# Kernel tuning notes

Measured on AMD Instinct MI355X. Metric: run time of the kernel, lower is better.

## Reference

```python
"""Hybrid decoder layer stack: parallel MoBA block-sparse attention and differential attention branches
merged by per-channel sigmoid gates, a squared-ReLU MLP channel mixer, sandwich RMSNorm around every
sub-layer, and gated per-layer input embeddings.

Inputs:  x (BATCH, SEQ, D_MODEL) float32 residual stream; p (DEPTH, BATCH, SEQ, 256) float32 per-layer inputs;
         per-layer parameters stacked along a leading DEPTH axis.
Output:  (BATCH, SEQ, D_MODEL) residual stream after DEPTH layers.
"""
import math
import jax, jax.numpy as jnp
from jax import lax
import numpy as np

D_MODEL = 2048
BATCH = 2
SEQ = 16384
DEPTH = 1

HEAD_DIM = 128
MOBA_HEADS = D_MODEL // (2 * HEAD_DIM)
MOBA_BLOCK = 256
MOBA_TOPK = 3
MOBA_Q_CHUNK = 64
DIFF_HEADS = D_MODEL // (4 * HEAD_DIM)
DIFF_V_DIM = 2 * HEAD_DIM
DIFF_Q_BLOCK = 128
ROT_DIM = HEAD_DIM // 4
ROPE_THETA = 500000.0
D_FF = 4 * D_MODEL
PLE_DIM = 256
NORM_EPS = 1e-6
MOBA_WIDTH = MOBA_HEADS * HEAD_DIM
DIFF_QK_WIDTH = DIFF_HEADS * 2 * HEAD_DIM
DIFF_V_WIDTH = DIFF_HEADS * DIFF_V_DIM
IN_WIDTH = 3 * MOBA_WIDTH + 2 * DIFF_QK_WIDTH + DIFF_V_WIDTH + 2 * D_MODEL


F32 = jnp.float32


def rmsnorm(x, g):
    xf = x.astype(F32)
    y = xf * lax.rsqrt(jnp.mean(xf * xf, axis=-1, keepdims=True) + NORM_EPS)
    return (y * g.astype(F32)).astype(x.dtype)


def partial_rope(x, pos_f):
    half = ROT_DIM // 2
    inv_freq = 1.0 / (ROPE_THETA ** (jnp.arange(half, dtype=F32) * 2.0 / ROT_DIM))
    ang = pos_f[:, None] * inv_freq[None, :]
    cos, sin = jnp.cos(ang), jnp.sin(ang)
    xf = x.astype(F32)
    x1 = xf[..., :half]
    x2 = xf[..., half:ROT_DIM]
    out = jnp.concatenate([x1 * cos - x2 * sin, x2 * cos + x1 * sin, xf[..., ROT_DIM:]], axis=-1)
    return out.astype(x.dtype)


def moba_attention(q, k, v):
    B, H, S, Dh = q.shape
    nb = -(-S // MOBA_BLOCK)
    topk = min(MOBA_TOPK, nb)
    pad = nb * MOBA_BLOCK - S
    k_p = jnp.pad(k, ((0, 0), (0, 0), (0, pad), (0, 0)))
    v_p = jnp.pad(v, ((0, 0), (0, 0), (0, pad), (0, 0)))
    k_blk = k_p.reshape(B, H, nb, MOBA_BLOCK, Dh)
    v_blk = v_p.reshape(B, H, nb, MOBA_BLOCK, Dh)
    k_mean = jnp.mean(k_blk.astype(F32), axis=3)
    nc = S // MOBA_Q_CHUNK
    q_ch = jnp.moveaxis(q.reshape(B, H, nc, MOBA_Q_CHUNK, Dh), 2, 0)
    bi = jnp.arange(B)[:, None, None, None]
    hi = jnp.arange(H)[None, :, None, None]
    blk_ids = jnp.arange(nb)
    scale = Dh ** -0.5

    def chunk(args):
        ci, qc = args
        q_start = ci * MOBA_Q_CHUNK
        cur = q_start // MOBA_BLOCK
        gate = jnp.einsum('bhqd,bhnd->bhqn', qc.astype(F32), k_mean)
        gate = jnp.where(blk_ids < cur, gate, -jnp.inf)
        _, idx = lax.top_k(gate, topk)
        valid = idx < cur
        k_sel = k_blk[bi, hi, idx]
        v_sel = v_blk[bi, hi, idx]
        s_sel = jnp.einsum('bhqd,bhqjkd->bhqjk', qc, k_sel).astype(F32) * scale
        s_sel = jnp.where(valid[..., None], s_sel, -jnp.inf)
        s_sel = s_sel.reshape(B, H, MOBA_Q_CHUNK, topk * MOBA_BLOCK)
        own0 = cur * MOBA_BLOCK
        k_own = lax.dynamic_slice_in_dim(k_p, own0, MOBA_BLOCK, axis=2)
        v_own = lax.dynamic_slice_in_dim(v_p, own0, MOBA_BLOCK, axis=2)
        s_own = jnp.einsum('bhqd,bhkd->bhqk', qc, k_own).astype(F32) * scale
        q_pos = q_start + jnp.arange(MOBA_Q_CHUNK)
        k_pos = own0 + jnp.arange(MOBA_BLOCK)
        s_own = jnp.where(k_pos[None, :] <= q_pos[:, None], s_own, -jnp.inf)
        probs = jax.nn.softmax(jnp.concatenate([s_sel, s_own], axis=-1), axis=-1).astype(v.dtype)
        p_sel = probs[..., :topk * MOBA_BLOCK].reshape(B, H, MOBA_Q_CHUNK, topk, MOBA_BLOCK)
        p_own = probs[..., topk * MOBA_BLOCK:]
        return (jnp.einsum('bhqjk,bhqjkd->bhqd', p_sel, v_sel)
                + jnp.einsum('bhqk,bhkd->bhqd', p_own, v_own))

    out = lax.map(chunk, (jnp.arange(nc), q_ch))
    return jnp.moveaxis(out, 0, 2).reshape(B, H, S, Dh)


def diff_attention(q, k, v, lam, sub_g, lambda_init):
    B, H, _, S, Dh = q.shape
    nq = S // DIFF_Q_BLOCK
    q_bl = jnp.moveaxis(q.reshape(B, H, 2, nq, DIFF_Q_BLOCK, Dh), 3, 0)
    k_pos = jnp.arange(S)
    scale = Dh ** -0.5

    def block(args):
        bidx, qb = args
        s = jnp.einsum('bhcqd,bhckd->bhcqk', qb, k).astype(F32) * scale
        q_pos = bidx * DIFF_Q_BLOCK + jnp.arange(DIFF_Q_BLOCK)
        s = jnp.where(k_pos[None, :] <= q_pos[:, None], s, -jnp.inf)
        pr = jax.nn.softmax(s, axis=-1)
        attn = (pr[:, :, 0] - lam * pr[:, :, 1]).astype(v.dtype)
        return jnp.einsum('bhqk,bhkd->bhqd', attn, v)

    out = lax.map(block, (jnp.arange(nq), q_bl))
    out = jnp.moveaxis(out, 0, 2).reshape(B, H, S, DIFF_V_DIM)
    return (rmsnorm(out, sub_g) * (1.0 - lambda_init)).astype(v.dtype)


def setup_inputs(seed: int = 0) -> dict:
    key = jax.random.key(seed)
    ks = jax.random.split(key, 24)
    n = lambda k_, shape, s: jax.random.normal(k_, shape, F32) * s
    gain = lambda k_, dim: 1.0 + 0.02 * jax.random.normal(k_, (DEPTH, dim), F32)
    return {
        "x": n(ks[0], (BATCH, SEQ, D_MODEL), 1.0),
        "p": n(ks[1], (DEPTH, BATCH, SEQ, PLE_DIM), 1.0),
        "w_in": n(ks[2], (DEPTH, D_MODEL, IN_WIDTH), D_MODEL ** -0.5),
        "w_br_moba": n(ks[3], (DEPTH, MOBA_WIDTH, D_MODEL), MOBA_WIDTH ** -0.5),
        "w_br_diff": n(ks[4], (DEPTH, DIFF_V_WIDTH, D_MODEL), DIFF_V_WIDTH ** -0.5),
        "w_out": n(ks[5], (DEPTH, D_MODEL, D_MODEL), D_MODEL ** -0.5),
        "lambda_q1": n(ks[6], (DEPTH, HEAD_DIM), 0.1),
        "lambda_k1": n(ks[7], (DEPTH, HEAD_DIM), 0.1),
        "lambda_q2": n(ks[8], (DEPTH, HEAD_DIM), 0.1),
        "lambda_k2": n(ks[9], (DEPTH, HEAD_DIM), 0.1),
        "diff_subln_g": gain(ks[10], DIFF_V_DIM),
        "g_mix_pre": gain(ks[11], D_MODEL),
        "g_mix_post": gain(ks[12], D_MODEL),
        "w_up": n(ks[13], (DEPTH, D_MODEL, D_FF), D_MODEL ** -0.5),
        "w_down": n(ks[14], (DEPTH, D_FF, D_MODEL), D_FF ** -0.5),
        "g_mlp_pre": gain(ks[15], D_MODEL),
        "g_mlp_post": gain(ks[16], D_MODEL),
        "w_ple_proj": n(ks[17], (DEPTH, PLE_DIM, D_MODEL), PLE_DIM ** -0.5),
        "w_ple_gate": n(ks[18], (DEPTH, D_MODEL, D_MODEL), D_MODEL ** -0.5),
        "g_ple_pre": gain(ks[19], D_MODEL),
        "g_ple_post": gain(ks[20], D_MODEL),
    }


def reference(x, p, w_in, w_br_moba, w_br_diff, w_out, lambda_q1, lambda_k1, lambda_q2, lambda_k2,
              diff_subln_g, g_mix_pre, g_mix_post, w_up, w_down, g_mlp_pre, g_mlp_post,
              w_ple_proj, w_ple_gate, g_ple_pre, g_ple_post):
    B, S, _ = x.shape
    pos_f = jnp.arange(S, dtype=F32)
    widths = [MOBA_WIDTH, MOBA_WIDTH, MOBA_WIDTH, DIFF_QK_WIDTH, DIFF_QK_WIDTH, DIFF_V_WIDTH, D_MODEL]
    split_points = [int(v) for v in np.cumsum(widths)]
    h = x
    for i in range(DEPTH):
        lambda_init = 0.8 - 0.6 * math.exp(-0.3 * i)
        u = rmsnorm(h, g_mix_pre[i])
        proj = u @ w_in[i]
        qa, ka, va, qb, kb, vb, ga, gb = jnp.split(proj, split_points, axis=-1)
        to_heads = lambda t: t.reshape(B, S, MOBA_HEADS, HEAD_DIM).transpose(0, 2, 1, 3)
        qa = partial_rope(to_heads(qa), pos_f)
        ka = partial_rope(to_heads(ka), pos_f)
        va = to_heads(va)
        oa = moba_attention(qa, ka, va)
        to_sub = lambda t: t.reshape(B, S, DIFF_HEADS, 2, HEAD_DIM).transpose(0, 2, 3, 1, 4)
        qb = partial_rope(to_sub(qb), pos_f)
        kb = partial_rope(to_sub(kb), pos_f)
        vb = vb.reshape(B, S, DIFF_HEADS, DIFF_V_DIM).transpose(0, 2, 1, 3)
        lam = (jnp.exp(jnp.sum(lambda_q1[i].astype(F32) * lambda_k1[i].astype(F32)))
               - jnp.exp(jnp.sum(lambda_q2[i].astype(F32) * lambda_k2[i].astype(F32)))
               + lambda_init)
        ob = diff_attention(qb, kb, vb, lam, diff_subln_g[i], lambda_init)
        ya = oa.transpose(0, 2, 1, 3).reshape(B, S, MOBA_WIDTH) @ w_br_moba[i]
        yb = ob.transpose(0, 2, 1, 3).reshape(B, S, DIFF_V_WIDTH) @ w_br_diff[i]
        mixed = jax.nn.sigmoid(ga) * ya + jax.nn.sigmoid(gb) * yb
        h = h + rmsnorm(mixed @ w_out[i], g_mix_post[i])
        u2 = rmsnorm(h, g_mlp_pre[i])
        ff = jnp.square(jax.nn.relu(u2 @ w_up[i])) @ w_down[i]
        h = h + rmsnorm(ff, g_mlp_post[i])
        gate = jax.nn.sigmoid(rmsnorm(h, g_ple_pre[i]) @ w_ple_gate[i])
        e = (p[i] @ w_ple_proj[i]) * gate
        h = h + rmsnorm(e, g_ple_post[i])
    return h
```

## Files before the change

### kernel.hip

```cpp
#include <hip/hip_runtime.h>
#include <hip/hip_bf16.h>
#include <cstdio>
#include <cstdint>
#include <cmath>
namespace pg8 {
#define PG8_LAS __attribute__((address_space(3)))
typedef unsigned short bf16_t;
typedef short bf16x8 __attribute__((ext_vector_type(8)));
typedef float f32x4 __attribute__((ext_vector_type(4)));
typedef unsigned u32x4 __attribute__((ext_vector_type(4)));
constexpr int BM = 256, BK = 64, HALF = 128, HTB = HALF * BK * 2  , STAGE_BYTES = 8 * HTB, NXCD = 8, WGM = 8;

__host__ __device__ __forceinline__ int lds_byte(int r, int c) { const int st = (r >> 4) * 2 + (c >> 5), rr = r & 15, cc = c & 31, ob = rr * 64 + cc * 2; return st * 1024 + (ob ^ (((ob >> 9) & 1) << 5)); }
__host__ __device__ __forceinline__ void stage_rc(int b, int& R, int& C) { const int st = b / 1024, sb = b % 1024, swz = sb ^ (((sb >> 9) & 1) << 5); R = (st >> 1) * 16 + swz / 64; C = (st & 1) * 32 + (swz % 64) / 2; }
__host__ __device__ __forceinline__ int perm32(int rho) { const int n = rho >> 4, i = rho & 15; return 8 * (i >> 2) + 4 * n + (i & 3); }

struct Unit { int pm, pn; };
struct Gemm { const bf16_t* A; const bf16_t* Bt; int M, N, K; };

struct StaticOrder {
    int nM, nN, nwg, G, c;
    __host__ __device__ void init(int M, int N, int G_, int c_) { nM = M / BM; nN = N / BM; nwg = nM * nN; G = G_; c = c_; }
    __host__ __device__ bool next(int i, Unit& u) const {
        const long L = (long)i * G + c; if (L >= nwg) return false;
// ... 718 lines not shown
        __builtin_amdgcn_s_waitcnt(0);
        unsigned nloc = b.st[0], nx = b.st[1];
        if (nloc == 0u) { xcd_barrier_complete(bar, b.x, nloc, nx); b.st[0] = nloc; b.st[1] = nx; }
        const unsigned old = xb_add(&bar[XB_XSUB(b.x)], 1u);
        const unsigned gen = old / nloc;
        if (old + 1u == (gen + 1u) * nloc) {
            __builtin_amdgcn_fence(__ATOMIC_RELEASE, "agent");
            asm volatile("s_waitcnt vmcnt(0)" ::: "memory");
            const unsigned og = xb_add(&bar[XB_TOP], 1u);
            const unsigned tg = og / nx;
            if (og + 1u == (tg + 1u) * nx) xb_add(&bar[XB_TOPGEN], 1u);
            else XB_SPIN(xb_ld(&bar[XB_TOPGEN]) == tg, bar);
            __builtin_amdgcn_fence(__ATOMIC_ACQUIRE, "agent");
            xb_add(&bar[XB_XGEN(b.x)], 1u);
            asm volatile("s_waitcnt vmcnt(0)" ::: "memory");
        } else {
            XB_SPIN(xb_ld(&bar[XB_XGEN(b.x)]) == gen, bar);
            __builtin_amdgcn_fence(__ATOMIC_ACQUIRE, "agent");
            asm volatile("s_waitcnt vmcnt(0)" ::: "memory");
        }
    }
    __syncthreads();
}

struct Args { const float* in[21]; float* out; unsigned char* ws; int ph_lo, ph_hi, coop, pad; };

__device__ __forceinline__ void p0_transpose_item(const float* W, int K, int N, bf16* WT, LAS float* scr, int item, int lane, int ldt = 0) {
    if (ldt == 0) ldt = K;
    const int nblk = N / 64, kb = item / nblk, nb = item % nblk, k0 = 64 * kb, n0 = 64 * nb;
    const int lr = lane >> 4, lc = (lane & 15) * 4;
    f32x4 v[16];
#pragma unroll
    for (int i = 0; i < 16; ++i) v[i] = ntload((const f32x4*)(W + (size_t)(k0 + 4 * i + lr) * N + n0 + lc));
#pragma unroll
    for (int i = 0; i < 16; ++i) { LAS float* d = scr + (4 * i + lr) * 65 + lc; d[0] = v[i].x; d[1] = v[i].y; d[2] = v[i].z; d[3] = v[i].w; }
    LDS_WAIT(); asm volatile("" ::: "memory");
    const int c = lane & 7;
#pragma unroll
    for (int j = 0; j < 8; ++j) { const int n = (lane >> 3) + 8 * j; const LAS float* sp = scr + (8 * c) * 65 + n;
        v4u o; o.x = pk2(sp[0 * 65], sp[1 * 65]); o.y = pk2(sp[2 * 65], sp[3 * 65]); o.z = pk2(sp[4 * 65], sp[5 * 65]); o.w = pk2(sp[6 * 65], sp[7 * 65]);
        *(GAS v4u*)(WT + (size_t)(n0 + n) * ldt + k0 + 8 * c) = o; }
    LDS_WAIT(); asm volatile("" ::: "memory");
}
__device__ __forceinline__ void rms_rows2_to_bf16(const float* xrow0, const float* xrow1, const float* g, bf16* orow0, bf16* orow1, int lane) {
    f32x4 v[2][8];
#pragma unroll
    for (int j = 0; j < 4; ++j) { const float* p0 = xrow0 + j * 512 + lane * 8; const float* p1 = xrow1 + j * 512 + lane * 8;
        v[0][2 * j] = ntload((const f32x4*)p0); v[0][2 * j + 1] = ntload((const f32x4*)(p0 + 4)); v[1][2 * j] = ntload((const f32x4*)p1); v[1][2 * j + 1] = ntload((const f32x4*)(p1 + 4)); }
#pragma unroll
    for (int k = 0; k < 2; ++k) { float s = 0.f; bf16* orow = k ? orow1 : orow0;
#pragma unroll
        for (int j = 0; j < 8; ++j) s += (v[k][j].x * v[k][j].x + v[k][j].y * v[k][j].y) + (v[k][j].z * v[k][j].z + v[k][j].w * v[k][j].w);
        const float rstd = 1.0f / sqrtf(wave_sum(s) * (1.f / DM) + NORM_EPS);
#pragma unroll
        for (int j = 0; j < 4; ++j) { const float* gp = g + j * 512 + lane * 8; const f32x4 g0 = *(const f32x4*)gp, g1 = *(const f32x4*)(gp + 4); const f32x4 a = v[k][2 * j] * rstd * g0, b = v[k][2 * j + 1] * rstd * g1;
            v4u o; o.x = pk2(a.x, a.y); o.y = pk2(a.z, a.w); o.z = pk2(b.x, b.y); o.w = pk2(b.z, b.w); *(v4u*)(orow + j * 512 + lane * 8) = o; } }
}
template <bool BASE_BF, bool OUT_BF>
__device__ __forceinline__ void row_pass(const bf16* Y, const void* basev, const float* gA, void* outv, const float* gB, bf16* xn, int gw, int NGW, int lane, int ldx = DM, const float* pin = nullptr) {
    const float* base = (const float*)basev; const bf16* baseb = (const bf16*)basev; float* outh = (float*)outv; bf16* outb = (bf16*)outv;
    for (int row0 = gw; row0 < T; row0 += 2 * NGW) {
        f32x4 h[2][8]; v4u yw[2][4];
#pragma unroll
        for (int k = 0; k < 2; ++k)
#pragma unroll
            for (int j = 0; j < 4; ++j) { const size_t off = (size_t)(row0 + k * NGW) * DM + j * 512 + lane * 8; yw[k][j] = ntload((const v4u*)(Y + off));
                if constexpr (BASE_BF) { const v4u bw = ntload((const v4u*)(baseb + off)); h[k][2 * j] = (f32x4){bflo(bw.x), bfhi(bw.x), bflo(bw.y), bfhi(bw.y)}; h[k][2 * j + 1] = (f32x4){bflo(bw.z), bfhi(bw.z), bflo(bw.w), bfhi(bw.w)}; }
                else { h[k][2 * j] = ntload((const f32x4*)(base + off)); h[k][2 * j + 1] = ntload((const f32x4*)(base + off + 4)); } }
#pragma unroll
        for (int k = 0; k < 2; ++k) { const int row = row0 + k * NGW;
            f32x4 y[8]; float s = 0.f;
#pragma unroll
            for (int j = 0; j < 4; ++j) { const v4u w = yw[k][j]; y[2 * j] = (f32x4){bflo(w.x), bfhi(w.x), bflo(w.y), bfhi(w.y)}; y[2 * j + 1] = (f32x4){bflo(w.z), bfhi(w.z), bflo(w.w), bfhi(w.w)}; }
#pragma unroll
            for (int j = 0; j < 8; ++j) s += (y[j].x * y[j].x + y[j].y * y[j].y) + (y[j].z * y[j].z + y[j].w * y[j].w);
            const float r1 = 1.0f / sqrtf(wave_sum(s) * (1.f / DM) + NORM_EPS); float s2 = 0.f;
#pragma unroll
            for (int j = 0; j < 4; ++j) { const int c = j * 512 + lane * 8; const f32x4 g0 = *(const f32x4*)(gA + c), g1 = *(const f32x4*)(gA + c + 4);
                h[k][2 * j] = h[k][2 * j] + y[2 * j] * r1 * g0; h[k][2 * j + 1] = h[k][2 * j + 1] + y[2 * j + 1] * r1 * g1;
                if constexpr (OUT_BF) { const f32x4 a = h[k][2 * j], b = h[k][2 * j + 1]; v4u o; o.x = pk2(a.x, a.y); o.y = pk2(a.z, a.w); o.z = pk2(b.x, b.y); o.w = pk2(b.z, b.w); ntstore(o, (v4u*)(outb + (size_t)row * DM + c)); }
                else { ntstore(h[k][2 * j], (f32x4*)(outh + (size_t)row * DM + c)); ntstore(h[k][2 * j + 1], (f32x4*)(outh + (size_t)row * DM + c + 4)); } }
            if (xn) {
#pragma unroll
                for (int j = 0; j < 8; ++j) s2 += (h[k][j].x * h[k][j].x + h[k][j].y * h[k][j].y) + (h[k][j].z * h[k][j].z + h[k][j].w * h[k][j].w);
                const float r2 = 1.0f / sqrtf(wave_sum(s2) * (1.f / DM) + NORM_EPS);
#pragma unroll
                for (int j = 0; j < 4; ++j) { const int c = j * 512 + lane * 8; const f32x4 g0 = *(const f32x4*)(gB + c), g1 = *(const f32x4*)(gB + c + 4); const f32x4 a = h[k][2 * j] * r2 * g0, b = h[k][2 * j + 1] * r2 * g1;
                    v4u o; o.x = pk2(a.x, a.y); o.y = pk2(a.z, a.w); o.z = pk2(b.x, b.y); o.w = pk2(b.z, b.w); *(v4u*)(xn + (size_t)row * ldx + c) = o; }
                if (pin) { const f32x4 pv = *(const f32x4*)(pin + (size_t)row * PLE + lane * 4); v2u o; o.x = pk2(pv.x, pv.y); o.y = pk2(pv.z, pv.w); *(v2u*)(xn + (size_t)row * ldx + DM + lane * 4) = o; }
            }
        }
    }
}

typedef swa::BlockRef<swa::bf16, swa::bf16> ABlock;
__device__ __forceinline__ ABlock attn_ref(int head, int qb, unsigned char* ws, float* dout) {
    const swa::bf16* QKVs = (const swa::bf16*)(ws + WS_QKV); ABlock r;
    const int b = head >> 4, hd = (head >> 2) & 3, c = (head >> 1) & 1, j = head & 1; const int sh = b * NH8 + hd * 2 + c, vh = b * NH8 + hd * 2 + j;
    r.Q = QKVs + 3 * SEC_ELEMS + ((size_t)sh * SEQ + (size_t)qb * 256) * 128; r.K = QKVs + 4 * SEC_ELEMS + (size_t)sh * SEQ * 128; r.V = QKVs + 5 * SEC_ELEMS + (size_t)vh * SEQ * 128;
    r.O = (swa::bf16*)dout + ((size_t)b * SEQ + (size_t)qb * 256) * 4096 + hd * 512 + c * 256 + j * 128;
    r.ldo = 4096; r.rows = nullptr; r.dst = nullptr; r.stat = nullptr; r.P0 = qb * 256;
    return r;
}
constexpr int MOBA_PER = 320, MOBA_ITEMS = 16 * MOBA_PER;
__device__ __forceinline__ bool moba_valid(int L, const int* nblk) { const int bh = L / MOBA_PER, k = L - bh * MOBA_PER; return k >= 256 || k < nblk[bh]; }
__device__ __forceinline__ int moba_next(int L, int G, const int* nblk) { do { L += G; } while (L < MOBA_ITEMS && !moba_valid(L, nblk)); return L; }
__device__ __forceinline__ ABlock moba_ref(int L, unsigned char* ws, float* dout) {
    const swa::bf16* QKVs = (const swa::bf16*)(ws + WS_QKV); ABlock r;
    const int bh = L / MOBA_PER, k = L - bh * MOBA_PER; int j, lp, p0;
    if (k < 256) { const int2 t = ((const int2*)(ws + WS_TAB))[bh * 256 + k]; j = t.x; lp = t.y; p0 = 256; } else { j = k - 256; lp = 65536 + j * 256; p0 = 0; }
    r.Q = QKVs + (size_t)bh * SEQ * 128; r.K = QKVs + 1 * SEC_ELEMS + ((size_t)bh * SEQ + (size_t)j * 256) * 128; r.V = QKVs + 2 * SEC_ELEMS + ((size_t)bh * SEQ + (size_t)j * 256) * 128;
    r.O = (swa::bf16*)dout; r.ldo = 128; r.rows = (const int*)(ws + WS_ROWL) + (size_t)bh * LSTR + lp; r.dst = (const int*)(ws + WS_DSTL) + (size_t)bh * LSTR + lp; r.stat = (float*)(ws + WS_STATS); r.P0 = p0;
    return r;
}

__global__ void __launch_bounds__(NWAVES * 64, 2) mk_fwd(Args args) {
    extern __shared__ __attribute__((aligned(16))) unsigned char lds[];
    LAS unsigned char* L = (LAS unsigned char*)lds;
    const int tid = threadIdx.x, lane = tid & 63, wave = __builtin_amdgcn_readfirstlane(tid >> 6);
    const int G = gridDim.x, bx = blockIdx.x;
    const int vcu = (G % 8 == 0) ? (bx % 8) * (G / 8) + bx / 8 : bx;
    const int gw = vcu * NWAVES + wave, NGW = G * NWAVES;
    unsigned char* ws = args.ws;
#define x_in (args.in[0])
#define p_in (args.in[1])
#define Win_t ((bf16*)(ws + WS_WIN))
#define Wa_t ((bf16*)(ws + WS_WA))
#define Wb_t ((bf16*)(ws + WS_WB))
#define Wout_t ((bf16*)(ws + WS_WOUT))
#define Wup_t ((bf16*)(ws + WS_WUP))
#define Wdn_t ((bf16*)(ws + WS_WDN))
#define Wpg_t ((bf16*)(ws + WS_WPG))
#define Wpp_t ((bf16*)(ws + WS_WPP))
#define XN ((bf16*)(ws + WS_XN))
#define PB ((bf16*)(ws + WS_PB))
#define QKV ((bf16*)(ws + WS_QKV))
#define SG ((bf16*)(ws + WS_SG))
#define OAB ((bf16*)(ws + WS_XN))
#define MIX ((bf16*)(ws + WS_MIX))
#define HID ((bf16*)(ws + WS_HID))
#define G3 ((bf16*)(ws + WS_G3))
#define Y ((bf16*)(ws + WS_Y))
#define rope ((float*)(ws + WS_ROPE))
#define kmean ((float*)(ws + WS_KMEAN))
#define out (args.out)
    const int lo = args.ph_lo, hi = args.ph_hi;
#define IN(k) (lo <= (k) && (k) < hi)
#define SEAM(k) do { if (IN(k) && IN((k) + 1)) { if (args.coop) { if (args.pad == 0x5eed) { asm volatile("s_waitcnt vmcnt(0) lgkmcnt(0)" ::: "memory"); cg::this_grid().sync(); }     \
        xcd_barrier(xbar); } } } while (0)
    volatile LAS unsigned* bst = (volatile LAS unsigned*)(L + LDS_BYTES - 64);
    if (tid < 2) bst[tid] = 0u;
    __syncthreads();
    XcdBarrier xbar; xbar.bar = (unsigned*)(ws + WS_BAR); xbar.x = 0; xbar.st = bst;
    if (args.coop) xbar = xcd_barrier_post((unsigned*)(ws + WS_BAR), bst);

    if (IN(0)) {
        LAS float* scr = (LAS float*)(L + wave * 16896);
        constexpr int I_IN = (DM / 64) * (INW / 64), I_BR = (1024 / 64) * (DM / 64), I_OUT = (DM / 64) * (DM / 64), I_UP = (DM / 64) * (DFF / 64), I_DN = (DFF / 64) * (DM / 64), I_PP = (PLE / 64) * (DM / 64);
        constexpr int NITEMS = I_IN + 2 * I_BR + I_OUT + I_UP + I_DN + I_OUT + I_PP;
        for (int it = gw; it < NITEMS; it += NGW) {
            int r = it;
            if (r < I_IN) { p0_transpose_item(args.in[2], DM, INW, Win_t, scr, r, lane); continue; } r -= I_IN;
            if (r < I_BR) { p0_transpose_item(args.in[3], 1024, DM, Wa_t, scr, r, lane, 2048); continue; } r -= I_BR;
            if (r < I_BR) { p0_transpose_item(args.in[4], 1024, DM, Wa_t + 1024, scr, r, lane, 2048); continue; } r -= I_BR;
            if (r < I_OUT) { p0_transpose_item(args.in[5], DM, DM, Wout_t, scr, r, lane); continue; } r -= I_OUT;
            if (r < I_UP) { p0_transpose_item(args.in[13], DM, DFF, Wup_t, scr, r, lane); continue; } r -= I_UP;
            if (r < I_DN) { p0_transpose_item(args.in[14], DFF, DM, Wdn_t, scr, r, lane); continue; } r -= I_DN;
            if (r < I_OUT) { p0_transpose_item(args.in[18], DM, DM, Wpg_t, scr, r, lane, DM + PLE); continue; } r -= I_OUT;
            p0_transpose_item(args.in[17], PLE, DM, Wpg_t + DM, scr, r, lane, DM + PLE);
        }
        for (int m = gw; m < T; m += 2 * NGW) rms_rows2_to_bf16(x_in + (size_t)m * DM, x_in + (size_t)(m + NGW) * DM, args.in[11], XN + (size_t)m * DM, XN + (size_t)(m + NGW) * DM, lane);
        if (bx == 0) { for (int i = tid; i < 16 * 64 + 16; i += 512) { if (i < 1024) ((int*)(ws + WS_CNT))[i] = 0; else ((int*)(ws + WS_NBLK))[i - 1024] = 0; } }
        for (int i = bx * 512 + tid; i < 16 * 64 * 128; i += G * 512) kmean[i] = 0.f;
        for (int i = bx * 512 + tid; i < SEQ * 16; i += G * 512) { const int pos = i >> 4, k = i & 15;
            double fr_ = 1.0; for (int j_ = 0; j_ < k; ++j_) fr_ *= 0.4403666026717805;
            const float angf = (float)pos * (float)fr_; const double a = (double)angf;
            const double TWO_PI = 6.283185307179586476925286766559; double q = __builtin_rint(a / TWO_PI); double r = a - q * TWO_PI;
            const double r2 = r * r; double sn = 1.0, cs = 1.0;
            sn = 1.0 - r2 / (22.0 * 23.0); sn = 1.0 - r2 / (20.0 * 21.0) * sn; sn = 1.0 - r2 / (18.0 * 19.0) * sn; sn = 1.0 - r2 / (16.0 * 17.0) * sn; sn = 1.0 - r2 / (14.0 * 15.0) * sn; sn = 1.0 - r2 / (12.0 * 13.0) * sn;
            sn = 1.0 - r2 / (10.0 * 11.0) * sn; sn = 1.0 - r2 / (8.0 * 9.0) * sn; sn = 1.0 - r2 / (6.0 * 7.0) * sn; sn = 1.0 - r2 / (4.0 * 5.0) * sn; sn = 1.0 - r2 / (2.0 * 3.0) * sn; sn = r * sn;
            cs = 1.0 - r2 / (21.0 * 22.0); cs = 1.0 - r2 / (19.0 * 20.0) * cs; cs = 1.0 - r2 / (17.0 * 18.0) * cs; cs = 1.0 - r2 / (15.0 * 16.0) * cs; cs = 1.0 - r2 / (13.0 * 14.0) * cs; cs = 1.0 - r2 / (11.0 * 12.0) * cs;
            cs = 1.0 - r2 / (9.0 * 10.0) * cs; cs = 1.0 - r2 / (7.0 * 8.0) * cs; cs = 1.0 - r2 / (5.0 * 6.0) * cs; cs = 1.0 - r2 / (3.0 * 4.0) * cs; cs = 1.0 - r2 / (1.0 * 2.0) * cs;
            rope[(size_t)pos * 32 + k] = (float)cs; rope[(size_t)pos * 32 + 16 + k] = (float)sn; }
    }
    SEAM(0);
    if (IN(1)) {
        pg8::Gemm g{XN, Win_t, T, INW, DM}; pg8::StaticOrder S; S.init(T, INW, G, bx);
        pg8::EpiInProj E{QKV, SG, (const float*)rope, kmean};
        pg8::gemm_phase<pg8::EpiInProj, pg8::StaticOrder, true, true>(L, g, S, E);
    }
    SEAM(1);
    if (IN(3)) {
        char* Kl = (char*)lds;
        const int lane_ = tid & 63, r32 = lane_ & 31, hi = lane_ >> 5;
        const int sr = tid >> 4, sc = (tid & 15) * 8, kws = KSWZ(sr, sc * 2);
        int bh_loaded = -1;
        for (int u = vcu; u < 16 * 64; u += G) {
            const int bh = u & 15, qb = u >> 4;
            if (bh != bh_loaded) {
                __syncthreads();
#pragma unroll
                for (int h2 = 0; h2 < 2; ++h2) { const float* kp = kmean + ((size_t)bh * 64 + sr + 32 * h2) * 128 + sc; const f32x4 a = *(const f32x4*)kp, b = *(const f32x4*)(kp + 4);
                    const float v[8] = {a.x, a.y, a.z, a.w, b.x, b.y, b.z, b.w}; unsigned hb[8], lb[8];
#pragma unroll
                    for (int e = 0; e < 8; ++e) { hb[e] = f2bf(v[e]); lb[e] = f2bf(v[e] - __uint_as_float(hb[e] << 16)); }
                    v4u wh, wl; wh.x = hb[0] | (hb[1] << 16); wh.y = hb[2] | (hb[3] << 16); wh.z = hb[4] | (hb[5] << 16); wh.w = hb[6] | (hb[7] << 16);
                    wl.x = lb[0] | (lb[1] << 16); wl.y = lb[2] | (lb[3] << 16); wl.z = lb[4] | (lb[5] << 16); wl.w = lb[6] | (lb[7] << 16);
                    *(v4u*)(Kl + kws + h2 * 32 * 256) = wh; *(v4u*)(Kl + swa::SHM_K + kws + h2 * 32 * 256) = wl; }
                __syncthreads();
                bh_loaded = bh;
            }
            const int row = wave * 32 + r32;
            swa::bf16x8 qr[8];
            { const swa::bf16* qp = (const swa::bf16*)QKV + ((size_t)bh * SEQ + (size_t)qb * 256 + row) * 128 + hi * 8;
#pragma unroll
              for (int d0 = 0; d0 < 8; ++d0) qr[d0] = swa::load8<swa::bf16>(qp + d0 * 16); }
            swa::f32x16 ph0, ph1, pl0, pl1;
            swa::qkt_r<0>(ph0, ph1, Kl, r32, hi, qr); swa::qkt_r<1>(pl0, pl1, Kl, r32, hi, qr);
            float g0 = -__builtin_inff(), g1 = g0, g2 = g0; int i0 = -1, i1 = -1, i2 = -1;
#define INS3(gv, iv) do { const float g_ = (gv); const int i_ = (iv); if (g_ > g0) { g2 = g1; i2 = i1; g1 = g0; i1 = i0; g0 = g_; i0 = i_; } else if (g_ > g1) { g2 = g1; i2 = i1; g1 = g_; i1 = i_; } else if (g_ > g2) { g2 = g_; i2 = i_; } } while (0)
#pragma unroll
            for (int r = 0; r < 16; ++r) { const int n = swa::crow(r, hi); if (n < qb) INS3(ph0[r] + pl0[r], n); }
#pragma unroll
            for (int r = 0; r < 16; ++r) { const int n = 32 + swa::crow(r, hi); if (n < qb) INS3(ph1[r] + pl1[r], n); }
            { const float pg0 = __shfl_xor(g0, 32), pg1 = __shfl_xor(g1, 32), pg2 = __shfl_xor(g2, 32); const int pi0 = __shfl_xor(i0, 32), pi1 = __shfl_xor(i1, 32), pi2 = __shfl_xor(i2, 32);
              INS3(pg0, pi0); INS3(pg1, pi1); INS3(pg2, pi2); }
#undef INS3
            if (hi == 0) {
                const int grow = qb * 256 + row; int s0 = -1, s1 = -1, s2 = -1; int* cnt = (int*)(ws + WS_CNT) + bh * 64; float2* stt = (float2*)(ws + WS_STATS);
                float2 none; none.x = -1e30f; none.y = 0.f;
                if (i0 >= 0) s0 = atomicAdd(cnt + i0, 1); else stt[(size_t)(bh * 4 + 0) * SEQ + grow] = none;
                if (i1 >= 0) s1 = atomicAdd(cnt + i1, 1); else stt[(size_t)(bh * 4 + 1) * SEQ + grow] = none;
                if (i2 >= 0) s2 = atomicAdd(cnt + i2, 1); else stt[(size_t)(bh * 4 + 2) * SEQ + grow] = none;
                int4 rec; rec.x = (i0 & 255) | ((i1 & 255) << 8) | ((i2 & 255) << 16); rec.y = s0; rec.z = s1; rec.w = s2;
                ((int4*)(ws + WS_SEL))[(size_t)bh * SEQ + grow] = rec; }
        }
        __syncthreads();
    }
    SEAM(3);
    if (IN(4)) {
        LAS int* cn = (LAS int*)L; LAS int* offs = cn + 64;
        int* ROWL = (int*)(ws + WS_ROWL); int* DSTL = (int*)(ws + WS_DSTL);
        for (int u = vcu; u < 16 * 64; u += G) {
            const int bh = u & 15, chunk = u >> 4;
            __syncthreads();
            if (tid < 64) cn[tid] = ((const int*)(ws + WS_CNT))[bh * 64 + tid];
            __syncthreads();
            if (tid == 0) { int a = 0; for (int j = 0; j < 64; ++j) { offs[j] = a; a += (cn[j] + 255) & ~255; } offs[64] = a; }
            __syncthreads();
            int* rl = ROWL + (size_t)bh * LSTR; int* dl = DSTL + (size_t)bh * LSTR;
            if (tid < 256) { const int row = chunk * 256 + tid; const int4 rec = ((const int4*)(ws + WS_SEL))[(size_t)bh * SEQ + row];
                const int j0 = rec.x & 255, j1 = (rec.x >> 8) & 255, j2 = (rec.x >> 16) & 255;
                if (j0 != 255) { const int gp = offs[j0] + rec.y; rl[gp] = row; dl[gp] = (bh * 4 + 0) * SEQ + row; }
                if (j1 != 255) { const int gp = offs[j1] + rec.z; rl[gp] = row; dl[gp] = (bh * 4 + 1) * SEQ + row; }
                if (j2 != 255) { const int gp = offs[j2] + rec.w; rl[gp] = row; dl[gp] = (bh * 4 + 2) * SEQ + row; }
                rl[65536 + row] = row; dl[65536 + row] = (bh * 4 + 3) * SEQ + row; }
            if (chunk == 0) {
                for (int idx = tid; idx < 64 * 256; idx += 512) { const int j = idx >> 8, c = cn[j], pos = c + (idx & 255);
                    if (pos < ((c + 255) & ~255)) { rl[offs[j] + pos] = 0; dl[offs[j] + pos] = -1; } }
                if (tid == 0) { int k = 0; int2* tab = (int2*)(ws + WS_TAB) + bh * 256;
                    for (int j = 0; j < 64; ++j) { const int nb = (cn[j] + 255) >> 8; for (int b_ = 0; b_ < nb; ++b_) { if (k < 256) { int2 t; t.x = j; t.y = offs[j] + 256 * b_; tab[k] = t; } ++k; } }
                    ((int*)(ws + WS_NBLK))[bh] = k < 256 ? k : 256; }
            }
        }
        __syncthreads();
    }
    SEAM(4);
    if (IN(5)) {
        const int* nblk = (const int*)(ws + WS_NBLK);
        static_assert(swa::MOBA_LDS_BYTES <= LDS_BYTES - 64, "MoBA short-block LDS");
        int Lc = vcu; if (!moba_valid(Lc, nblk)) Lc = moba_next(Lc, G, nblk);
        if (Lc < MOBA_ITEMS) {
            ABlock cur = moba_ref(Lc, ws, out); swa::MobaStage ST; swa::moba_prime(cur, ST);
            for (;;) { const int Ln = moba_next(Lc, G, nblk); const bool has_next = Ln < MOBA_ITEMS;
                ABlock nxt = cur; if (has_next) nxt = moba_ref(Ln, ws, out);
                swa::moba_block(cur, nxt, has_next, (char*)lds, ST);
                if (!has_next) break;
                cur = nxt; Lc = Ln; }
        }
        __syncthreads();
    }
    SEAM(5);
    if (IN(6)) {
        const float2* stt = (const float2*)(ws + WS_STATS); const bf16* PART = (const bf16*)out; constexpr float C2 = 1.4426950408889634f * 0.08838834764831845f;
        for (int u0 = gw; u0 < 16 * SEQ; u0 += 4 * NGW) {
            float2 st[4][4]; unsigned pw[4][4];
#pragma unroll
            for (int k = 0; k < 4; ++k) { const int u = u0 + k * NGW, bh = u >> 14, row = u & (SEQ - 1);
#pragma unroll
                for (int s_ = 0; s_ < 4; ++s_) { const size_t di = (size_t)(bh * 4 + s_) * SEQ + row; st[k][s_] = stt[di]; pw[k][s_] = ntload((const unsigned*)(PART + di * 128 + lane * 2)); } }
#pragma unroll
            for (int k = 0; k < 4; ++k) { const int u = u0 + k * NGW, bh = u >> 14, row = u & (SEQ - 1);
                float M = -1e30f;
#pragma unroll
                for (int s_ = 0; s_ < 4; ++s_) if (st[k][s_].y > 0.f) M = fmaxf(M, st[k][s_].x);
                float a0 = 0.f, a1 = 0.f, den = 0.f;
#pragma unroll
                for (int s_ = 0; s_ < 4; ++s_) { const bool ok = st[k][s_].y > 0.f; const float w = ok ? st[k][s_].y * __builtin_amdgcn_exp2f((st[k][s_].x - M) * C2) : 0.f;
                    a0 += ok ? w * bflo(pw[k][s_]) : 0.f; a1 += ok ? w * bfhi(pw[k][s_]) : 0.f; den += w; }
                const float inv = 1.0f / den;
                *(unsigned*)(OAB + ((size_t)(bh >> 3) * SEQ + row) * 2048 + (bh & 7) * 128 + lane * 2) = pk2(a0 * inv, a1 * inv); } }
    }
    SEAM(6);
    if (IN(7)) {
        constexpr int NITEM = 32 * 32;
        int Lc = vcu;
        if (Lc < NITEM) {
            int head = Lc >> 5, xx = Lc & 31, pass = 0;
            ABlock cur = attn_ref(head, xx, ws, out);
            swa::Seam<swa::bf16> S;
            swa::causal_swa_prime<swa::bf16, swa::bf16>(cur, SEQ, (char*)lds, S);
            for (;;) {
                const bool more_pass = pass == 0, more_item = Lc + G < NITEM, last = !more_pass && !more_item;
                int headn = head, xn = xx, passn = pass + 1, Ln = Lc;
                if (!more_pass) { passn = 0; Ln = more_item ? Lc + G : Lc; headn = Ln >> 5; xn = Ln & 31; }
                const int qbn = passn ? 63 - xn : xn;
                ABlock nxt = cur;
                if (!last) nxt = attn_ref(headn, qbn, ws, out);
                swa::causal_swa_block<swa::bf16, swa::bf16>(cur, nxt, SEQ, SEQ, (char*)lds, S);
                if (last) break;
                cur = nxt; head = headn; xx = xn; pass = passn; Lc = Ln;
            }
        }
        __syncthreads();
    }
    SEAM(7);
    if (IN(8)) {
        float lam;
        { const float* q1 = args.in[6]; const float* k1 = args.in[7]; const float* q2 = args.in[8]; const float* k2 = args.in[9];
          const float s1 = wave_sum(q1[lane] * k1[lane] + q1[lane + 64] * k1[lane + 64]), s2 = wave_sum(q2[lane] * k2[lane] + q2[lane + 64] * k2[lane + 64]);
          lam = __expf(s1) - __expf(s2) + LAMBDA_INIT; }
        const bf16* AD = (const bf16*)out; const float* sg = args.in[10];
        const f32x4 gg = *(const f32x4*)(sg + lane * 4);
        for (int u0 = gw; u0 < T * 4; u0 += 4 * NGW) {
            v2u w0[4], w1[4];
#pragma unroll
            for (int k = 0; k < 4; ++k) { const int u = u0 + k * NGW, t = u >> 2, hd = u & 3; const bf16* a = AD + (size_t)t * 4096 + hd * 512 + lane * 4; w0[k] = ntload((const v2u*)a); w1[k] = ntload((const v2u*)(a + 256)); }
#pragma unroll
            for (int k = 0; k < 4; ++k) { const int u = u0 + k * NGW, t = u >> 2, hd = u & 3;
                f32x4 d; d.x = bflo(w0[k].x) - lam * bflo(w1[k].x); d.y = bfhi(w0[k].x) - lam * bfhi(w1[k].x); d.z = bflo(w0[k].y) - lam * bflo(w1[k].y); d.w = bfhi(w0[k].y) - lam * bfhi(w1[k].y);
                const float ss = wave_sum((d.x * d.x + d.y * d.y) + (d.z * d.z + d.w * d.w));
                const float r = (1.0f - LAMBDA_INIT) / sqrtf(ss * (1.f / 256.f) + NORM_EPS);
                v2u o; o.x = pk2(d.x * r * gg.x, d.y * r * gg.y); o.y = pk2(d.z * r * gg.z, d.w * r * gg.w);
                *(v2u*)(OAB + (size_t)t * 2048 + 1024 + hd * 256 + lane * 4) = o; } }
    }
    SEAM(8);
    if (IN(9)) { pg8::Gemm g{OAB, Wa_t, T, DM, 2048}; pg8::StaticOrder S; S.init(T, DM, G, bx); pg8::EpiGate2 E{MIX, SG};
        pg8::gemm_phase<pg8::EpiGate2, pg8::StaticOrder, true, true, true>(L, g, S, E); }
    SEAM(9);
    if (IN(11)) { pg8::Gemm g{MIX, Wout_t, T, DM, DM}; pg8::StaticOrder S; S.init(T, DM, G, bx); pg8::EpiT<0> E{Y, DM, nullptr, 0};
        pg8::gemm_phase<pg8::EpiT<0>, pg8::StaticOrder, true, true>(L, g, S, E); }
    SEAM(11);
    if (IN(12)) row_pass<false, true>(Y, x_in, args.in[12], out, args.in[15], XN, gw, NGW, lane);
    SEAM(12);
    if (IN(13)) { pg8::Gemm g{XN, Wup_t, T, DFF, DM}; pg8::StaticOrder S; S.init(T, DFF, G, bx); pg8::EpiT<1> E{HID, DFF, nullptr, 0};
        pg8::gemm_phase<pg8::EpiT<1>, pg8::StaticOrder, true, true>(L, g, S, E); }
    SEAM(13);
    if (IN(14)) { pg8::Gemm g{HID, Wdn_t, T, DM, DFF}; pg8::StaticOrder S; S.init(T, DM, G, bx); pg8::EpiT<0> E{Y, DM, nullptr, 0};
        pg8::gemm_phase<pg8::EpiT<0>, pg8::StaticOrder, true, true>(L, g, S, E); }
    SEAM(14);
    if (IN(15)) row_pass<true, true>(Y, out, args.in[16], ws + WS_H2, args.in[19], (bf16*)(ws + WS_XN3), gw, NGW, lane, DM + PLE, p_in);
    SEAM(15);
    if (IN(16)) { pg8::Gemm g{(bf16*)(ws + WS_XN3), Wpg_t, T, DM, DM + PLE}; pg8::StaticOrder S; S.init(T, DM, G, bx); pg8::EpiPle E{Y, G3};
        pg8::gemm_phase<pg8::EpiPle, pg8::StaticOrder, true, true, true>(L, g, S, E); }
    SEAM(17);
    if (IN(18)) row_pass<true, false>(Y, ws + WS_H2, args.in[20], out, nullptr, nullptr, gw, NGW, lane);
#undef IN
#undef SEAM
#undef x_in
#undef p_in
#undef Win_t
#undef Wa_t
#undef Wb_t
#undef Wout_t
#undef Wup_t
#undef Wdn_t
#undef Wpg_t
#undef Wpp_t
#undef XN
#undef PB
#undef QKV
#undef SG
#undef OAB
#undef MIX
#undef HID
#undef G3
#undef Y
#undef rope
#undef kmean
#undef out
}

extern "C" void kernel_launch(void* const* d_in, const int* in_sizes, int n_in, void* d_out, int out_size, void* d_ws, size_t ws_size, hipStream_t stream) {
    static int grid = 0;
    if (grid == 0) {
        if (n_in != 21 || out_size != T * DM || ws_size < WS_TOP) { fprintf(stderr, "kernel_launch: unexpected shapes n_in %d out %d ws %zu\n", n_in, out_size, ws_size); grid = -1; return; }
        int dev = 0, cus = 0, per_cu = 0;
        (void)hipGetDevice(&dev); (void)hipDeviceGetAttribute(&cus, hipDeviceAttributeMultiprocessorCount, dev);
        if (hipFuncSetAttribute((const void*)mk_fwd, hipFuncAttributeMaxDynamicSharedMemorySize, LDS_BYTES) != hipSuccess) { fprintf(stderr, "kernel_launch: hipFuncSetAttribute failed\n"); grid = -1; return; }
        if (hipOccupancyMaxActiveBlocksPerMultiprocessor(&per_cu, (const void*)mk_fwd, NWAVES * 64, LDS_BYTES) != hipSuccess || per_cu < 1) { fprintf(stderr, "kernel_launch: occupancy query says %d\n", per_cu); per_cu = 1; }
        (void)hipGetLastError();
        grid = cus * 1;
        if (grid <= 0) grid = 256;
    }
    if (grid < 0) return;
    (void)hipMemsetAsync((unsigned char*)d_ws + WS_BAR, 0, WS_BAR_BYTES, stream);
    Args a{};
    for (int i = 0; i < 21; ++i) a.in[i] = (const float*)d_in[i];
    a.out = (float*)d_out; a.ws = (unsigned char*)d_ws;
#if MK_ONE_LAUNCH
    a.ph_lo = 0; a.ph_hi = NPHASE; a.coop = 1;
    void* kargs[] = {&a};
    hipError_t e = hipLaunchCooperativeKernel((const void*)mk_fwd, dim3(grid), dim3(NWAVES * 64), kargs, LDS_BYTES, stream);
    if (e != hipSuccess) fprintf(stderr, "cooperative launch failed: %s (grid %d)\n", hipGetErrorString(e), grid);
#else
    for (int ph = 0; ph < NPHASE; ++ph) { a.ph_lo = ph; a.ph_hi = ph + 1; a.coop = 0;
        hipLaunchKernelGGL(mk_fwd, dim3(grid), dim3(NWAVES * 64), LDS_BYTES, stream, a); }
#endif
}
```

Before: 7.590 ms.

## Fuse differential-attention combine into attention phase and drop grid seam

```diff
diff --git a/kernel.hip b/kernel.hip
--- a/kernel.hip
+++ b/kernel.hip
@@ -1044,18 +1044,20 @@
                 *(unsigned*)(OAB + ((size_t)(bh >> 3) * SEQ + row) * 2048 + (bh & 7) * 128 + lane * 2) = pk2(a0 * inv, a1 * inv); } }
     }
     SEAM(6);
+    const bool fuse_dc = (G == 256);
     if (IN(7)) {
         constexpr int NITEM = 32 * 32;
         int Lc = vcu;
+#define DHEAD(L_) (((((L_) >> 5) & 7) << 2) + ((L_) >> 8))
         if (Lc < NITEM) {
-            int head = Lc >> 5, xx = Lc & 31, pass = 0;
+            int head = DHEAD(Lc), xx = Lc & 31, pass = 0;
             ABlock cur = attn_ref(head, xx, ws, out);
             swa::Seam<swa::bf16> S;
             swa::causal_swa_prime<swa::bf16, swa::bf16>(cur, SEQ, (char*)lds, S);
             for (;;) {
                 const bool more_pass = pass == 0, more_item = Lc + G < NITEM, last = !more_pass && !more_item;
                 int headn = head, xn = xx, passn = pass + 1, Ln = Lc;
-                if (!more_pass) { passn = 0; Ln = more_item ? Lc + G : Lc; headn = Ln >> 5; xn = Ln & 31; }
+                if (!more_pass) { passn = 0; Ln = more_item ? Lc + G : Lc; headn = DHEAD(Ln); xn = Ln & 31; }
                 const int qbn = passn ? 63 - xn : xn;
                 ABlock nxt = cur;
                 if (!last) nxt = attn_ref(headn, qbn, ws, out);
@@ -1064,10 +1066,32 @@
                 cur = nxt; head = headn; xx = xn; pass = passn; Lc = Ln;
             }
         }
+#undef DHEAD
+        asm volatile("s_waitcnt vmcnt(0)" ::: "memory");
         __syncthreads();
+        if (fuse_dc) {
+            float lam;
+            { const float* q1 = args.in[6]; const float* k1 = args.in[7]; const float* q2 = args.in[8]; const float* k2 = args.in[9];
+              const float s1 = wave_sum(q1[lane] * k1[lane] + q1[lane + 64] * k1[lane + 64]), s2 = wave_sum(q2[lane] * k2[lane] + q2[lane + 64] * k2[lane + 64]);
+              lam = __expf(s1) - __expf(s2) + LAMBDA_INIT; }
+            const bf16* AD = (const bf16*)out; const f32x4 gg = *(const f32x4*)(args.in[10] + lane * 4);
+            const int bhd = (vcu >> 5) & 7, b = bhd >> 2, hd = bhd & 3, x0 = vcu & 31;
+            for (int r0 = wave * 64; r0 < wave * 64 + 64; r0 += 4) {
+                v2u w0[4], w1[4]; size_t tt[4];
+#pragma unroll
+                for (int k = 0; k < 4; ++k) { const int r = r0 + k; const int qb = (r < 256) ? x0 : 63 - x0; tt[k] = (size_t)b * SEQ + (size_t)qb * 256 + (r & 255);
+                    const bf16* a = AD + tt[k] * 4096 + hd * 512 + lane * 4; w0[k] = *(const v2u*)a; w1[k] = *(const v2u*)(a + 256); }
+#pragma unroll
+                for (int k = 0; k < 4; ++k) {
+                    f32x4 d; d.x = bflo(w0[k].x) - lam * bflo(w1[k].x); d.y = bfhi(w0[k].x) - lam * bfhi(w1[k].x); d.z = bflo(w0[k].y) - lam * bflo(w1[k].y); d.w = bfhi(w0[k].y) - lam * bfhi(w1[k].y);
+                    const float ss = wave_sum((d.x * d.x + d.y * d.y) + (d.z * d.z + d.w * d.w));
+                    const float r = (1.0f - LAMBDA_INIT) / sqrtf(ss * (1.f / 256.f) + NORM_EPS);
+                    v2u o; o.x = pk2(d.x * r * gg.x, d.y * r * gg.y); o.y = pk2(d.z * r * gg.z, d.w * r * gg.w);
+                    *(v2u*)(OAB + tt[k] * 2048 + 1024 + hd * 256 + lane * 4) = o; } }
+        }
     }
     SEAM(7);
-    if (IN(8)) {
+    if (IN(8) && !fuse_dc) {
         float lam;
         { const float* q1 = args.in[6]; const float* k1 = args.in[7]; const float* q2 = args.in[8]; const float* k2 = args.in[9];
           const float s1 = wave_sum(q1[lane] * k1[lane] + q1[lane + 64] * k1[lane + 64]), s2 = wave_sum(q2[lane] * k2[lane] + q2[lane + 64] * k2[lane + 64]);
@@ -1086,7 +1110,7 @@
                 v2u o; o.x = pk2(d.x * r * gg.x, d.y * r * gg.y); o.y = pk2(d.z * r * gg.z, d.w * r * gg.w);
                 *(v2u*)(OAB + (size_t)t * 2048 + 1024 + hd * 256 + lane * 4) = o; } }
     }
-    SEAM(8);
+    if (!fuse_dc) SEAM(8);
     if (IN(9)) { pg8::Gemm g{OAB, Wa_t, T, DM, 2048}; pg8::StaticOrder S; S.init(T, DM, G, bx); pg8::EpiGate2 E{MIX, SG};
         pg8::gemm_phase<pg8::EpiGate2, pg8::StaticOrder, true, true, true>(L, g, S, E); }
     SEAM(9);
```

Measured after the change: 7.568 ms. About the same (-0.3%).
